# Performance work log

Hardware: AMD Instinct MI355X
Metric: run time of the kernel (lower is better)

Reference implementation:

```python
"""Two layers of a hybrid decoder trunk with parallel gated token-mixer branches.

Each layer: h = RMSNorm_pre(x); one combined input projection h @ w_in whose columns are
partitioned among three mixers (MoBA block-sparse attention with partial rotary, short
gated convolution, stick-breaking attention) plus three D_MODEL-wide merge gates. Each
branch output is multiplied by its own SiLU gate path, projected to D_MODEL, and the
branches are merged by per-channel sigmoid gates; one output projection follows.
Sandwich norm: x <- x + RMSNorm_post(out).

Inputs: x (BATCH, SEQ, D_MODEL) float32 plus per-layer parameters stacked on a leading
DEPTH axis. Output: (BATCH, SEQ, D_MODEL).
"""
import jax, jax.numpy as jnp
from jax import lax

D_MODEL = 4096
BATCH = 2
SEQ = 4096
DEPTH = 2

HEAD_DIM = 128
BRANCH_WIDTH = D_MODEL // 2
N_HEADS_A = BRANCH_WIDTH // HEAD_DIM
N_HEADS_C = BRANCH_WIDTH // HEAD_DIM
MOBA_BLOCK = 256
MOBA_TOPK = 3
Q_BLOCK = 128
ROPE_THETA = 500000.0
ROPE_DIM = HEAD_DIM // 4
CONV_WIDTH = 3
N_BRANCHES = 3
RMS_EPS = 1e-6
IN_COLS = 12 * BRANCH_WIDTH + N_BRANCHES * D_MODEL


def rms_norm(x, g):
    xf = x.astype(jnp.float32)
    y = xf * lax.rsqrt(jnp.mean(xf * xf, axis=-1, keepdims=True) + RMS_EPS)
    return (y * g.astype(jnp.float32)).astype(x.dtype)


def split_heads(t, n_heads):
    b, s, _ = t.shape
    return t.reshape(b, s, n_heads, HEAD_DIM).transpose(0, 2, 1, 3)


def merge_heads(t):
    b, h, s, d = t.shape
    return t.transpose(0, 2, 1, 3).reshape(b, s, h * d)


def partial_rope(x, pos):
    half = ROPE_DIM // 2
    inv_freq = ROPE_THETA ** (-jnp.arange(half, dtype=jnp.float32) / half)
    ang = pos.astype(jnp.float32)[:, None] * inv_freq[None, :]
    cos = jnp.cos(ang).astype(x.dtype)
    sin = jnp.sin(ang).astype(x.dtype)
    x1 = x[..., :half]
    x2 = x[..., half:ROPE_DIM]
    rest = x[..., ROPE_DIM:]
    return jnp.concatenate([x1 * cos - x2 * sin, x2 * cos + x1 * sin, rest], axis=-1)


def moba_attention(q, k, v):
    '''MoBA: per-query top-k past key blocks (scored by q . mean(k)) plus own causal block.'''
    b, h, s, d = q.shape
    n_blk = -(-s // MOBA_BLOCK)
    s_pad = n_blk * MOBA_BLOCK
    pad = ((0, 0), (0, 0), (0, s_pad - s), (0, 0))
    q = jnp.pad(q, pad)
    k = jnp.pad(k, pad)
    v = jnp.pad(v, pad)
    scale = d ** -0.5
    qf = q.reshape(b * h, s_pad, d)
    kb = k.reshape(b * h, n_blk, MOBA_BLOCK, d)
    vb = v.reshape(b * h, n_blk, MOBA_BLOCK, d)
    k_mean = jnp.mean(kb.astype(jnp.float32), axis=2)
    gate = jnp.einsum('nsd,nbd->nsb', qf.astype(jnp.float32), k_mean)
    q_blk = jnp.arange(s_pad) // MOBA_BLOCK
    past = jnp.arange(n_blk)[None, :] < q_blk[:, None]
    gate = jnp.where(past[None], gate, -jnp.inf)
    n_sel = min(MOBA_TOPK, n_blk)
    _, sel = lax.top_k(gate, n_sel)
    sel_ok = sel < q_blk[None, :, None]
    n_chunks = s_pad // Q_BLOCK
    bh_ids = jnp.repeat(jnp.arange(b * h), n_chunks)
    c_ids = jnp.tile(jnp.arange(n_chunks), b * h)

    def one_chunk(ids):
        bh, c = ids
        start = c * Q_BLOCK
        qc = lax.dynamic_slice_in_dim(qf[bh], start, Q_BLOCK, 0)
        idx = lax.dynamic_slice_in_dim(sel[bh], start, Q_BLOCK, 0)
        ok = lax.dynamic_slice_in_dim(sel_ok[bh], start, Q_BLOCK, 0)
        k_sel = kb[bh, idx]
        v_sel = vb[bh, idx]
        own = start // MOBA_BLOCK
        k_own = kb[bh, own]
        v_own = vb[bh, own]
        s_sel = jnp.einsum('qd,qnkd->qnk', qc, k_sel).astype(jnp.float32) * scale
        s_sel = jnp.where(ok[:, :, None], s_sel, -jnp.inf).reshape(Q_BLOCK, n_sel * MOBA_BLOCK)
        q_pos = start + jnp.arange(Q_BLOCK)
        k_pos = own * MOBA_BLOCK + jnp.arange(MOBA_BLOCK)
        s_own = jnp.einsum('qd,kd->qk', qc, k_own).astype(jnp.float32) * scale
        s_own = jnp.where(k_pos[None, :] <= q_pos[:, None], s_own, -jnp.inf)
        p = jax.nn.softmax(jnp.concatenate([s_sel, s_own], axis=-1), axis=-1).astype(v.dtype)
        p_sel = p[:, :n_sel * MOBA_BLOCK].reshape(Q_BLOCK, n_sel, MOBA_BLOCK)
        p_own = p[:, n_sel * MOBA_BLOCK:]
        return jnp.einsum('qnk,qnkd->qd', p_sel, v_sel) + jnp.einsum('qk,kd->qd', p_own, v_own)

    out = lax.map(one_chunk, (bh_ids, c_ids))
    return out.reshape(b, h, s_pad, d)[:, :, :s]


def stick_breaking_attention(q, k, v):
    '''A[t,s] = sigmoid(z_ts) * prod_{s<j<t} (1 - sigmoid(z_tj)), strictly causal, no positions.'''
    b, h, s, d = q.shape
    n_blocks = s // Q_BLOCK
    scale = d ** -0.5
    k_pos = jnp.arange(s)
    qb = q.reshape(b, h, n_blocks, Q_BLOCK, d).transpose(2, 0, 1, 3, 4)

    def one_block(args):
        q_blk, i = args
        z = jnp.einsum('bhqd,bhkd->bhqk', q_blk, k).astype(jnp.float32) * scale
        q_pos = i * Q_BLOCK + jnp.arange(Q_BLOCK)
        causal = k_pos[None, :] < q_pos[:, None]
        log_keep = jnp.where(causal, jax.nn.log_sigmoid(-z), 0.0)
        later = lax.cumsum(log_keep, axis=log_keep.ndim - 1, reverse=True) - log_keep
        a = jnp.where(causal, jnp.exp(jax.nn.log_sigmoid(z) + later), 0.0).astype(v.dtype)
        return jnp.einsum('bhqk,bhkd->bhqd', a, v)

    out = lax.map(one_block, (qb, jnp.arange(n_blocks)))
    return out.transpose(1, 2, 0, 3, 4).reshape(b, h, s, d)


def short_conv_mixer(b_gate, c_gate, u, conv_w):
    xc = c_gate * u
    w = xc.shape[-1]
    y = lax.conv_general_dilated(
        xc, conv_w[:, None, :].astype(xc.dtype), window_strides=(1,),
        padding=[(CONV_WIDTH - 1, 0)], dimension_numbers=('NWC', 'WIO', 'NWC'),
        feature_group_count=w)
    return b_gate * y


def hybrid_layer(x, pre_g, post_g, w_in, b_merge, conv_w, p_a, p_b, p_c, w_o):
    b, s, _ = x.shape
    h = rms_norm(x, pre_g)
    proj = jnp.einsum('bsd,dc->bsc', h, w_in)
    cuts = [BRANCH_WIDTH * i for i in range(1, 13)]
    (aq, ak, av, az, bb, bc, bx, bz, cq, ck, cv, cz, g) = jnp.split(proj, cuts, axis=-1)
    pos = jnp.arange(s)
    qa = partial_rope(split_heads(aq, N_HEADS_A), pos)
    ka = partial_rope(split_heads(ak, N_HEADS_A), pos)
    o_a = merge_heads(moba_attention(qa, ka, split_heads(av, N_HEADS_A))) * jax.nn.silu(az)
    o_b = short_conv_mixer(bb, bc, bx, conv_w) * jax.nn.silu(bz)
    o_c = merge_heads(stick_breaking_attention(
        split_heads(cq, N_HEADS_C), split_heads(ck, N_HEADS_C), split_heads(cv, N_HEADS_C))) * jax.nn.silu(cz)
    gates = jax.nn.sigmoid((g + b_merge).reshape(b, s, N_BRANCHES, D_MODEL))
    y = (gates[:, :, 0] * jnp.einsum('bsw,wd->bsd', o_a, p_a)
         + gates[:, :, 1] * jnp.einsum('bsw,wd->bsd', o_b, p_b)
         + gates[:, :, 2] * jnp.einsum('bsw,wd->bsd', o_c, p_c))
    out = jnp.einsum('bsd,de->bse', y, w_o)
    return x + rms_norm(out, post_g)


def setup_inputs(seed: int = 0) -> dict:
    key = jax.random.key(seed)
    ks = jax.random.split(key, 10)
    f32 = jnp.float32
    x = jax.random.normal(ks[0], (BATCH, SEQ, D_MODEL), f32)
    pre_norm_gain = 1.0 + 0.05 * jax.random.normal(ks[1], (DEPTH, D_MODEL), f32)
    post_norm_gain = 1.0 + 0.05 * jax.random.normal(ks[2], (DEPTH, D_MODEL), f32)
    w_in = jax.random.normal(ks[3], (DEPTH, D_MODEL, IN_COLS), f32) * D_MODEL ** -0.5
    b_merge_gate = 0.01 * jax.random.normal(ks[4], (DEPTH, N_BRANCHES * D_MODEL), f32)
    conv_w = jax.random.normal(ks[5], (DEPTH, CONV_WIDTH, BRANCH_WIDTH), f32) * CONV_WIDTH ** -0.5
    w_branch_a = jax.random.normal(ks[6], (DEPTH, BRANCH_WIDTH, D_MODEL), f32) * BRANCH_WIDTH ** -0.5
    w_branch_b = jax.random.normal(ks[7], (DEPTH, BRANCH_WIDTH, D_MODEL), f32) * BRANCH_WIDTH ** -0.5
    w_branch_c = jax.random.normal(ks[8], (DEPTH, BRANCH_WIDTH, D_MODEL), f32) * BRANCH_WIDTH ** -0.5
    w_out = jax.random.normal(ks[9], (DEPTH, D_MODEL, D_MODEL), f32) * D_MODEL ** -0.5
    return {'x': x, 'pre_norm_gain': pre_norm_gain, 'post_norm_gain': post_norm_gain,
            'w_in': w_in, 'b_merge_gate': b_merge_gate, 'conv_w': conv_w,
            'w_branch_a': w_branch_a, 'w_branch_b': w_branch_b, 'w_branch_c': w_branch_c,
            'w_out': w_out}


def reference(x, pre_norm_gain, post_norm_gain, w_in, b_merge_gate, conv_w,
              w_branch_a, w_branch_b, w_branch_c, w_out):
    for layer in range(DEPTH):
        x = hybrid_layer(x, pre_norm_gain[layer], post_norm_gain[layer], w_in[layer],
                         b_merge_gate[layer], conv_w[layer], w_branch_a[layer],
                         w_branch_b[layer], w_branch_c[layer], w_out[layer])
    return x
```

## Files before the change

### kernel.hip

```cpp
#include <hip/hip_runtime.h>
#include <cstdio>
#include <cstdint>
#define LAS __attribute__((address_space(3)))
#define GAS __attribute__((address_space(1)))
__device__ __forceinline__ int mk_lane() { int l; asm volatile("v_mbcnt_lo_u32_b32 %0, -1, 0\n\tv_mbcnt_hi_u32_b32 %0, -1, %0" : "=v"(l)); return l; }
namespace pg8 {
#define PG8_LAS __attribute__((address_space(3)))
typedef unsigned short bf16_t;
typedef short bf16x8 __attribute__((ext_vector_type(8)));
typedef float f32x4 __attribute__((ext_vector_type(4)));
typedef unsigned u32x4 __attribute__((ext_vector_type(4)));
typedef int i32x4 __attribute__((ext_vector_type(4)));
constexpr int BM = 256, BK = 64, HALF = 128, HTB = HALF * BK * 2  , STAGE_BYTES = 8 * HTB, NXCD = 8, WGM = 4;

__host__ __device__ __forceinline__ int lds_byte(int r, int c) { const int st = (r >> 4) * 2 + (c >> 5), rr = r & 15, cc = c & 31, ob = rr * 64 + cc * 2; return st * 1024 + (ob ^ (((ob >> 9) & 1) << 5)); }
__host__ __device__ __forceinline__ void stage_rc(int b, int& R, int& C) { const int st = b / 1024, sb = b % 1024, swz = sb ^ (((sb >> 9) & 1) << 5); R = (st >> 1) * 16 + swz / 64; C = (st & 1) * 32 + (swz % 64) / 2; }
__host__ __device__ __forceinline__ int perm32(int rho) { const int n = rho >> 4, i = rho & 15; return 8 * (i >> 2) + 4 * n + (i & 3); }

struct Unit { int pm, pn; };
struct Gemm { const bf16_t* A; const bf16_t* Bt; int M, N, K, pad; };

struct StaticOrder {
    int nM, nN, nwg, G, c;
    __host__ __device__ void init(int M, int N, int G_, int c_) { nM = M / BM; nN = N / BM; nwg = nM * nN; G = G_; c = c_; }
// ... 83 lines not shown
            PG8_LDA(At, 0, 1); PG8_STAGE(PG8_SB(0, 0), b2, voffB); PG8_STAGE(PG8_SB(0, 1), b2 + hstep, voffB);
            PG8_WAIT_V(6); PG8_WAIT_L(0); PG8_BAR; PG8_MMA(1, 0, At, B0); PG8_SCHED; PG8_STAGE(PG8_SA(0, 0), a2, voffA); PG8_SCHED; PG8_MMA(1, 1, At, B1); PG8_BAR; PG8_SCHED;
#else
            PG8_LDA(At, 0, 1); PG8_STAGE(PG8_SB(0, 0), b2, voffB); PG8_STAGE(PG8_SB(0, 1), b2 + hstep, voffB); PG8_STAGE(PG8_SA(0, 0), a2, voffA);
            PG8_WAIT_V(8); PG8_WAIT_L(0); PG8_BAR; PG8_MMA(1, 0, At, B0); PG8_MMA(1, 1, At, B1); PG8_BAR; PG8_SCHED;
#endif
            PG8_LDB(B0, 1, 0); PG8_LDB(B1, 1, 1); PG8_SCHED; PG8_LDA(At, 1, 0); PG8_STAGE(PG8_SA(0, 1), a2 + hstep, voffA);
            PG8_WAIT_V(8); PG8_WAIT_L(0); PG8_BAR; PG8_MMA(0, 0, At, B0); PG8_MMA(0, 1, At, B1); PG8_BAR; PG8_SCHED;
#if PG8_SPLIT
            PG8_LDA(At, 1, 1); PG8_STAGE(PG8_SB(1, 0), b3, voffB); PG8_STAGE(PG8_SB(1, 1), b3 + hstep, voffB);
            PG8_WAIT_V(6); PG8_WAIT_L(0); PG8_BAR; PG8_MMA(1, 0, At, B0); PG8_SCHED; PG8_STAGE(PG8_SA(1, 0), a3, voffA); PG8_SCHED; PG8_MMA(1, 1, At, B1); PG8_BAR; PG8_SCHED;
#else
            PG8_LDA(At, 1, 1); PG8_STAGE(PG8_SB(1, 0), b3, voffB); PG8_STAGE(PG8_SB(1, 1), b3 + hstep, voffB); PG8_STAGE(PG8_SA(1, 0), a3, voffA);
            PG8_WAIT_V(8); PG8_WAIT_L(0); PG8_BAR; PG8_MMA(1, 0, At, B0); PG8_MMA(1, 1, At, B1); PG8_BAR; PG8_SCHED;
#endif
            } else {
            PG8_LDB(B0, 0, 0); PG8_SCHED; PG8_LDA(At, 0, 0); PG8_STAGE(PG8_SA(1, 1), a1 + hstep, voffA);
            PG8_WAIT_L(8); PG8_BAR; PG8_WAIT_L(0); PG8_MMA(0, 0, At, B0); PG8_BAR; PG8_SCHED;
            PG8_LDB(B1, 0, 1); PG8_STAGE(PG8_SB(0, 0), b2, voffB);
            PG8_BAR; PG8_WAIT_L(0); PG8_MMA(0, 1, At, B1); PG8_BAR;
            PG8_LDA(At, 0, 1); PG8_STAGE(PG8_SA(0, 0), a2, voffA);
            PG8_BAR; PG8_WAIT_L(0); PG8_MMA(1, 0, At, B0); PG8_BAR; PG8_SCHED;
            PG8_STAGE(PG8_SB(0, 1), b2 + hstep, voffB);
            PG8_WAIT_V(6); PG8_BAR; PG8_MMA(1, 1, At, B1); PG8_BAR;
            PG8_LDB(B0, 1, 0); PG8_SCHED; PG8_LDA(At, 1, 0); PG8_STAGE(PG8_SA(0, 1), a2 + hstep, voffA);
            PG8_WAIT_L(8); PG8_BAR; PG8_WAIT_L(0); PG8_MMA(0, 0, At, B0); PG8_BAR; PG8_SCHED;
            PG8_LDB(B1, 1, 1); PG8_STAGE(PG8_SB(1, 0), b3, voffB);
            PG8_BAR; PG8_WAIT_L(0); PG8_MMA(0, 1, At, B1); PG8_BAR;
            PG8_LDA(At, 1, 1); PG8_STAGE(PG8_SA(1, 0), a3, voffA);
            PG8_BAR; PG8_WAIT_L(0); PG8_MMA(1, 0, At, B0); PG8_BAR; PG8_SCHED;
            PG8_STAGE(PG8_SB(1, 1), b3 + hstep, voffB);
            PG8_WAIT_V(6); PG8_BAR; PG8_MMA(1, 1, At, B1); PG8_BAR;
            }
        }
        if constexpr (ALIGN_EPI) { if (wr == 0) PG8_BAR; }
        if constexpr (!Epi::AFTER_DRAIN) { E(acc, cur, wr, wc, fr, fq); S.done(cur); }
        if (!has_next) break;
        if (!Epi::keep(cur)) {
#pragma unroll
        for (int a = 0; a < 2; ++a)
#pragma unroll
            for (int b = 0; b < 2; ++b)
#pragma unroll
                for (int m = 0; m < 4; ++m)
#pragma unroll
                    for (int n = 0; n < 2; ++n) acc[a][b][m][n] = (f32x4){0.f, 0.f, 0.f, 0.f};
        }
        cur = nxt; cA = nA; cB = nB; ++ui;
        if constexpr (ALIGN_EPI) { if (wr == 1) PG8_BAR; }
    }
    PG8_WAIT_V(0);
    if constexpr (!ALIGN_EPI) { if (wr == 0) PG8_BAR; }
    PG8_BAR;
    if constexpr (Epi::AFTER_DRAIN) { E.fused(acc, cur, wr, wc, fr, fq, lds, wid, lane); S.done(cur); }
#undef PG8_SA
#undef PG8_SB
#undef PG8_STAGE
#undef PG8_LDA
#undef PG8_LDB
#undef PG8_MMA
#undef PG8_WAIT_V
#undef PG8_WAIT_L
#undef PG8_BAR
#undef PG8_SCHED
}
}
#define XB_TMO      128
#define XB_XCNT(j)  (256  + 64 * (j))
#define XB_XSUB(j)  (1280 + 64 * (j))
#define XB_XGEN(j)  (2304 + 64 * (j))
#define XB_TOP      3328
#define XB_TOPGEN   3392
#define XCD_BAR_WORDS 3456
#define XB_SPIN_CAP (1u << 18)

__device__ __forceinline__ unsigned xb_ld(unsigned* p)              { return __hip_atomic_load(p, __ATOMIC_RELAXED, __HIP_MEMORY_SCOPE_AGENT); }
__device__ __forceinline__ unsigned xb_add(unsigned* p, unsigned v) { return __hip_atomic_fetch_add(p, v, __ATOMIC_RELAXED, __HIP_MEMORY_SCOPE_AGENT); }
__device__ __forceinline__ unsigned xb_xcc_id() { return (unsigned)__builtin_amdgcn_s_getreg((3 << 11) | 20) & 0xFu; }
#define XB_SPIN(cond, bar) do { unsigned _sp = 0; while (cond) { __builtin_amdgcn_s_sleep(1); \
    if ((++_sp & 255u) == 0u) { if (xb_ld(&(bar)[XB_TMO])) break; if (_sp > XB_SPIN_CAP) { atomicAdd(&(bar)[XB_TMO], 1u); break; } } } } while (0)

struct XcdBarrier {
    unsigned* bar; unsigned x;
    volatile LAS unsigned* st;
};

__device__ __forceinline__ XcdBarrier xcd_barrier_post(unsigned* bar, volatile LAS unsigned* st) {
    XcdBarrier b; b.bar = bar; b.x = xb_xcc_id(); b.st = st;
    if (threadIdx.x == 0) (void)xb_add(&bar[XB_XCNT(b.x)], 1u);
    return b;
}
__device__ __forceinline__ void xcd_barrier_complete(unsigned* bar, unsigned x, unsigned& nloc, unsigned& nx) {
    const unsigned G = gridDim.x * gridDim.y * gridDim.z;
    unsigned sum, cnt, mine, sp = 0u;
    for (;;) {
        sum = 0u; cnt = 0u; mine = 0u;
#pragma unroll
        for (unsigned j = 0; j < 16; ++j) { const unsigned c = xb_ld(&bar[XB_XCNT(j)]); sum += c; cnt += (c > 0u) ? 1u : 0u; mine = (j == x) ? c : mine; }
        if (sum == G) break;
        __builtin_amdgcn_s_sleep(1);
        if ((++sp & 255u) == 0u) { if (xb_ld(&bar[XB_TMO])) break; if (sp > XB_SPIN_CAP) { atomicAdd(&bar[XB_TMO], 1u); break; } }
    }
    nloc = mine > 0u ? mine : 1u; nx = cnt > 0u ? cnt : 1u;
}

__device__ __forceinline__ void xcd_barrier(const XcdBarrier& b) {
    asm volatile("s_waitcnt vmcnt(0)" ::: "memory");
    __syncthreads();
    if (threadIdx.x == 0) {
        unsigned* bar = b.bar;
        __builtin_amdgcn_s_waitcnt(0);
        unsigned nloc = b.st[0], nx = b.st[1];
        if (nloc == 0u) { xcd_barrier_complete(bar, b.x, nloc, nx); b.st[0] = nloc; b.st[1] = nx; }
        const unsigned old = xb_add(&bar[XB_XSUB(b.x)], 1u);
        const unsigned gen = old / nloc;
        if (old + 1u == (gen + 1u) * nloc) {
            __builtin_amdgcn_fence(__ATOMIC_RELEASE, "agent");
            asm volatile("s_waitcnt vmcnt(0)" ::: "memory");
            const unsigned og = xb_add(&bar[XB_TOP], 1u);
            const unsigned tg = og / nx;
            if (og + 1u == (tg + 1u) * nx) xb_add(&bar[XB_TOPGEN], 1u);
            else XB_SPIN(xb_ld(&bar[XB_TOPGEN]) == tg, bar);
            __builtin_amdgcn_fence(__ATOMIC_ACQUIRE, "agent");
            xb_add(&bar[XB_XGEN(b.x)], 1u);
            asm volatile("s_waitcnt vmcnt(0)" ::: "memory");
        } else {
            XB_SPIN(xb_ld(&bar[XB_XGEN(b.x)]) == gen, bar);
            __builtin_amdgcn_fence(__ATOMIC_ACQUIRE, "agent");
            asm volatile("s_waitcnt vmcnt(0)" ::: "memory");
        }
    }
    __syncthreads();
}

typedef unsigned short bf16;
typedef float f32x4 __attribute__((ext_vector_type(4)));
typedef unsigned u32x4 __attribute__((ext_vector_type(4)));
typedef unsigned u32x2 __attribute__((ext_vector_type(2)));
typedef GAS unsigned gu32;
#define RLX_AGENT __ATOMIC_RELAXED, __HIP_MEMORY_SCOPE_AGENT
constexpr int DM = 4096, SEQ = 4096, NB = 2, M = NB * SEQ, BW = 2048, NH = 16, HD = 128, INC = 36864, DEPTH = 2;
constexpr int NT18 = 18;
constexpr float RMS_EPS = 1e-6f, ATT_SCALE = 0.08838834764831845f;
constexpr size_t MiB = 1u << 20;
constexpr size_t WS_CTL = 0, CTL_ZERO_BYTES = 32768, WS_ROPE = 1 * MiB, WS_KMEAN = 2 * MiB, WS_KM = 3 * MiB, WS_WIN = 4 * MiB, WIN_BYTES = 288 * MiB, WS_WBR = WS_WIN + 2 * WIN_BYTES, WBR_BYTES = 48 * MiB,
                 WS_WO = WS_WBR + 2 * WBR_BYTES, WO_BYTES = 32 * MiB, WS_H = WS_WO + 2 * WO_BYTES, WS_T = WS_H + 64 * MiB, T_BYTES = 32 * MiB, WS_OBR = WS_T + NT18 * T_BYTES,
                 WS_X1 = WS_OBR + 96 * MiB, WS_Y = WS_X1 + 64 * MiB, WS_OUT = WS_Y + 64 * MiB, WS_H8 = WS_OUT + 64 * MiB, WS_Y8 = WS_H8 + 32 * MiB, WS_END = WS_Y8 + 32 * MiB;
constexpr int NGATE = INC - 4 * BW, NPROJ = 4 * BW;
constexpr size_t W8_OFF = 128 * MiB;
constexpr size_t TE = (size_t)M * BW;
constexpr int CW_TMO = 0, CW_QCLAIM = 64, CW_XID = 1024, CW_GRP = 1536, CW_BAR = 4096;
constexpr int NWAVES = 8;
constexpr int RING_BYTES = 131072, LDS_BYTES = 147456, MISC_OFF = LDS_BYTES - 256;
constexpr int PH_PER_LAYER = 7, N_PHASES = 1 + DEPTH * PH_PER_LAYER;
#ifndef MK_PER_PHASE
#define MK_PER_PHASE 0
#endif

__device__ __forceinline__ float bf2f(unsigned short b) { return __uint_as_float(((unsigned)b) << 16); }
__device__ __forceinline__ unsigned f2bf(float f) { unsigned u = __float_as_uint(f); return (u + 0x7fffu + ((u >> 16) & 1u)) >> 16; }
__device__ __forceinline__ unsigned pk2(float lo, float hi) { return f2bf(lo) | (f2bf(hi) << 16); }
template <int X> __device__ __forceinline__ float swz_xor(float v) { return __uint_as_float((unsigned)__builtin_amdgcn_ds_swizzle((int)__float_as_uint(v), (X << 10) | 0x1f)); }
__device__ __forceinline__ float wave_sum(float v) {
    v += swz_xor<1>(v); v += swz_xor<2>(v); v += swz_xor<4>(v); v += swz_xor<8>(v); v += swz_xor<16>(v);
    auto rr = __builtin_amdgcn_permlane32_swap(__float_as_uint(v), __float_as_uint(v), false, false); return __uint_as_float(rr[0]) + __uint_as_float(rr[1]);
}
__device__ __forceinline__ float sigmoidf_(float z) { return __builtin_amdgcn_rcpf(1.0f + __builtin_amdgcn_exp2f(z * -1.4426950408889634f)); }
__device__ __forceinline__ float siluf_(float z) { return z * __builtin_amdgcn_rcpf(1.0f + __builtin_amdgcn_exp2f(z * -1.4426950408889634f)); }
__device__ __forceinline__ void unpack8(const u32x4 w, float (&f)[8]) {
    f[0] = __uint_as_float(w.x << 16); f[1] = __uint_as_float(w.x & 0xffff0000u); f[2] = __uint_as_float(w.y << 16); f[3] = __uint_as_float(w.y & 0xffff0000u);
    f[4] = __uint_as_float(w.z << 16); f[5] = __uint_as_float(w.z & 0xffff0000u); f[6] = __uint_as_float(w.w << 16); f[7] = __uint_as_float(w.w & 0xffff0000u); }
__device__ __forceinline__ void ld8(const bf16* p, float (&f)[8]) { unpack8(*(const u32x4*)p, f); }

namespace pg8 {
template <bool I8> struct EpiProjT {
    static constexpr bool PERM = true, AFTER_DRAIN = false; static __device__ __forceinline__ bool keep(const Unit&) { return false; }
    bf16_t* T; const float* rope; const float* bias; const float* sa; const float* sb; int all8;
    static __device__ __forceinline__ f32x4 dq(const f32x4& a, float sr, const f32x4& sc) { if (!I8) return a; const i32x4 c = __builtin_bit_cast(i32x4, a); f32x4 r;
#pragma unroll
        for (int e = 0; e < 4; ++e) r[e] = (float)c[e] * (sr * sc[e]);
        return r; }
    __device__ __forceinline__ void operator()(const f32x4 (&acc)[2][2][4][2], const Unit& u, int wr, int wc, int fr, int fq) const {
        { const int l_ = mk_lane(); fr = l_ & 15; fq = l_ >> 4; }
        const int up = I8 ? (all8 ? INC / BM - 1 : NGATE / BM - 1) - u.pn : u.pn;
        const int pn = !I8 ? up + 32 : all8 ? (u.pn < 48 ? u.pn + 96 : (u.pn < 112 ? u.pn - 16 : u.pn - 112)) : (up < 32 ? up : up + 32);
        const int row0 = u.pm * BM + wr * 64 + fr, t = pn >> 3, colt = (pn & 7) * BM;
        bf16_t* base = T + (size_t)t * TE; const int col0 = colt + wc * 32 + 8 * fq;
        const int mode = (t < 2) ? (wc == 0 ? 1 : 0) : ((t >= 4 && t < 8) ? 4 : ((t == 3 || t == 11) ? 2 : (t >= 12 ? 3 : 0)));
        f32x4 sbv[2][2]; float sav[2][4];
#pragma unroll
        for (int bj = 0; bj < 2; ++bj)
#pragma unroll
            for (int n = 0; n < 2; ++n) sbv[bj][n] = I8 ? *(const f32x4*)(sb + u.pn * BM + wc * 32 + 8 * fq + bj * HALF + 4 * n) : (f32x4){1.f, 1.f, 1.f, 1.f};
#pragma unroll
        for (int ai = 0; ai < 2; ++ai)
#pragma unroll
            for (int m = 0; m < 4; ++m) sav[ai][m] = I8 ? sa[row0 + ai * HALF + m * 16] : 1.f;
        if (I8) { asm volatile("s_waitcnt vmcnt(0)" ::: "memory");
#pragma unroll
            for (int bj = 0; bj < 2; ++bj)
#pragma unroll
                for (int n = 0; n < 2; ++n) asm volatile("" : "+v"(sbv[bj][n])); }
#define ACCV(ai_, bj_, m_, n_) dq(acc[ai_][bj_][m_][n_], sav[ai_][m_], sbv[bj_][n_])
#define EPI_STORE8(rowp_, v0_, v1_) do { u32x4 w_; w_.x = cvt_pk_bf16((v0_)[0], (v0_)[1]); w_.y = cvt_pk_bf16((v0_)[2], (v0_)[3]); w_.z = cvt_pk_bf16((v1_)[0], (v1_)[1]); w_.w = cvt_pk_bf16((v1_)[2], (v1_)[3]); *(u32x4*)(rowp_) = w_; } while (0)
        if (mode == 1) {
            const float sg = (fq < 2) ? -1.f : 1.f; f32x4 csn[4];
            { const f32x4* tp = (const f32x4*)(rope + ((size_t)(row0 & (SEQ - 1)) * 16 + 8 * (fq & 1)) * 2); csn[0] = tp[0]; csn[1] = tp[1]; csn[2] = tp[2]; csn[3] = tp[3]; }
#pragma unroll
            for (int ai = 0; ai < 2; ++ai)
#pragma unroll
                for (int m = 0; m < 4; ++m) { const int row = row0 + ai * HALF + m * 16; bf16_t* rowp = base + (size_t)row * BW + col0;
                    f32x4 cs[2][2]; cs[0][0] = csn[0]; cs[0][1] = csn[1]; cs[1][0] = csn[2]; cs[1][1] = csn[3];
                    if (ai * 4 + m < 7) { const int rown = row0 + ((ai * 4 + m + 1) >> 2) * HALF + ((ai * 4 + m + 1) & 3) * 16;
                        const f32x4* tp = (const f32x4*)(rope + ((size_t)(rown & (SEQ - 1)) * 16 + 8 * (fq & 1)) * 2); csn[0] = tp[0]; csn[1] = tp[1]; csn[2] = tp[2]; csn[3] = tp[3]; }
#pragma unroll
                    for (int bj = 0; bj < 2; ++bj) { f32x4 v[2];
#pragma unroll
                        for (int n = 0; n < 2; ++n) { f32x4 a = ACCV(ai, bj, m, n); f32x4 p;
#pragma unroll
                            for (int e = 0; e < 4; ++e) { auto rr = __builtin_amdgcn_permlane32_swap(__float_as_uint(a[e]), __float_as_uint(a[e]), false, false); p[e] = __uint_as_float(fq >= 2 ? rr[0] : rr[1]); }
                            a[0] = a[0] * cs[n][0][0] + sg * p[0] * cs[n][0][1]; a[1] = a[1] * cs[n][0][2] + sg * p[1] * cs[n][0][3];
                            a[2] = a[2] * cs[n][1][0] + sg * p[2] * cs[n][1][1]; a[3] = a[3] * cs[n][1][2] + sg * p[3] * cs[n][1][3]; v[n] = a; }
                        EPI_STORE8(rowp + bj * HALF, v[0], v[1]); } }
        } else if (mode == 4) {
            bf16_t* dst = T + (size_t)((wc < 2) ? 5 : 4) * TE + (pn - 32) * 64 + 32 * (wc & 1) + 8 * fq;
#pragma unroll
            for (int ai = 0; ai < 2; ++ai)
#pragma unroll
                for (int m = 0; m < 4; ++m) { f32x4 v[2];
#pragma unroll
                    for (int n = 0; n < 2; ++n) { const f32x4 a = ACCV(ai, 0, m, n); f32x4 b = ACCV(ai, 1, m, n);
                        if (wc >= 2) { b[0] = siluf_(b[0]); b[1] = siluf_(b[1]); b[2] = siluf_(b[2]); b[3] = siluf_(b[3]); }
                        v[n] = a * b; }
                    EPI_STORE8(dst + (size_t)(row0 + ai * HALF + m * 16) * BW, v[0], v[1]); }
// ... 513 lines not shown
        RESC(alB); __syncthreads();
        SBAR(); QKT(pA0, pA1, K_lds);
        STEP2(pB0, pB1, alB, SB); SBAR();
        SLOAD(SE, KEY0(j + 1 + SD < NT ? j + 1 + SD : j)); SBAR();
        pv_d0(o, vb0 + SHM_V, pa0, pa1, pa2, pa3); STEP1(pA0, pA1, alA, SA, j + 1);
        __syncthreads(); SWAIT(); SWRITE(1, SO);
        RESC(alA); __syncthreads();
    }
    SBAR(); QKT(pB0, pB1, K_lds + SHM_K);
    STEP2(pA0, pA1, alA, SA); SBAR();
    pv_d0(o, vb0, pa0, pa1, pa2, pa3); STEP1(pB0, pB1, alB, SB, NT - 1);
    __syncthreads(); RESC(alB);
    STEP2(pB0, pB1, alB, SB); SBAR();
    pv_d0(o, vb0 + SHM_V, pa0, pa1, pa2, pa3);
    asm volatile("s_waitcnt vmcnt(0)" ::: "memory");
    float rli[16];
    if (MODE == 0) { if (hi == 0) wsl[r32] = l_reg; asm volatile("s_waitcnt lgkmcnt(0)" ::: "memory");
#pragma unroll
        for (int r = 0; r < 16; ++r) rli[r] = __builtin_amdgcn_rcpf(wsl[crow(r, hi)]); }
    else {
#pragma unroll
        for (int r = 0; r < 16; ++r) rli[r] = 1.f; }
    __syncthreads();
    store_o_tile(o, rli, T.Z, T.O, (rowbase + i0 + wid * 32) * BW + h * HD, lds, wid, lane, r32, hi);
    __syncthreads();
#undef SLOAD
#undef SWRITE
#undef SWAIT
#undef KEY0
#undef STEP1
#undef STEP2
#undef RESC
#undef QKT
}

__device__ __forceinline__ void sb_unit(const MixTensors& T, int b, int h, int qb, LAS char* lds, const int wave_s) {
    const int lane = mk_lane(), wid = wave_s, tid = wid * 64 + lane, r32 = lane & 31, hi = lane >> 5;
    LAS char* V_lds = lds + OFF_V; LAS char* K_lds = lds + OFF_K; LAS int* dn = (LAS int*)(lds + OFF_WS);
    const size_t rowbase = (size_t)b * SEQ; const int i0 = qb * 256, qrow = i0 + wid * 32 + r32;
    const bf16* Kh = T.K + rowbase * BW + h * HD; const bf16* Vh = T.V + rowbase * BW + h * HD;
    bf16x8 qr[8];
    { const bf16* Qw = T.Q + (rowbase + qrow) * BW + h * HD + hi * 8;
#pragma unroll
      for (int d0 = 0; d0 < 8; ++d0) qr[d0] = *(const bf16x8*)(Qw + d0 * 16); }
    const int sr = tid >> 4, sc = (tid & 15) * 8, vst0 = v_st(sr, sc), vst1 = v_st(32 + sr, sc);
    const int vb0 = (int)(unsigned)(uintptr_t)V_lds + v_rd_base(lane);
    if (tid < 16) dn[tid] = 0;
    bf16x8 vs0, vs1, ks0, ks1;
#define SLOAD(k0) do { vs0 = *(const bf16x8*)(Vh + (size_t)((k0) + sr) * BW + sc); vs1 = *(const bf16x8*)(Vh + (size_t)((k0) + 32 + sr) * BW + sc); \
    ks0 = *(const bf16x8*)(Kh + (size_t)((k0) + sr) * BW + sc); ks1 = *(const bf16x8*)(Kh + (size_t)((k0) + 32 + sr) * BW + sc); } while (0)
#define SWRITE(bf) do { *(LAS bf16x8*)(V_lds + (bf) * SHM_V + vst0) = vs0; *(LAS bf16x8*)(V_lds + (bf) * SHM_V + vst1) = vs1; \
    *(LAS bf16x8*)(K_lds + (bf) * SHM_K + KSWZ(sr, sc * 2)) = ks0; *(LAS bf16x8*)(K_lds + (bf) * SHM_K + KSWZ(32 + sr, sc * 2)) = ks1; } while (0)
    const int NT = 4 * (qb + 1);
    float carry = 0.f; f32x16 o[4] = {}; bool wdone = false;
    SLOAD(64 * (NT - 1)); SWRITE(0); __syncthreads();
    for (int j = 0; j < NT; ++j) {
        const int bf = j & 1, key0 = 64 * (NT - 1 - j);
        if (j + 1 < NT) SLOAD(key0 - 64);
        if (!wdone && key0 < i0 + wid * 32 + 32) {
            f32x16 p0, p1; float S[8]; bf16x8 pa0, pa1, pa2, pa3;
            qkt(p0, p1, K_lds + bf * SHM_K, qr, r32, hi);
            if (key0 + 63 >= i0 + wid * 32) sb_part1<true>(p0, p1, S, qrow - key0 - 1, hi); else sb_part1<false>(p0, p1, S, 0, hi);
            sb_part2(p0, p1, S, carry, hi, pa0, pa1, pa2, pa3);
            pv_d0(o, vb0 + bf * SHM_V, pa0, pa1, pa2, pa3);
            wdone = __all(carry < -160.f);
        }
        if (lane == 0) dn[bf * 8 + wid] = wdone ? 1 : 0;
        if (j + 1 < NT) SWRITE(bf ^ 1);
        __syncthreads();
        if (__all(dn[bf * 8 + (lane & 7)] != 0)) break;
    }
    { float one16[16];
#pragma unroll
      for (int r = 0; r < 16; ++r) one16[r] = 1.f;
      store_o_tile(o, one16, T.Z, T.O, (rowbase + i0 + wid * 32) * BW + h * HD, lds, wid, lane, r32, hi); }
    __syncthreads();
#undef SLOAD
#undef SWRITE
}
#undef KSWZ
#undef SBAR
}

__device__ __forceinline__ void group_barrier(gu32* cnt, int local, unsigned* bar, int wave, unsigned target = 8u) {
    asm volatile("s_waitcnt vmcnt(0)" ::: "memory");
    __syncthreads();
    if (wave == 0) { if (mk_lane() == 0) {
        if (!local) { __builtin_amdgcn_fence(__ATOMIC_RELEASE, "agent"); asm volatile("s_waitcnt vmcnt(0)" ::: "memory"); }
        (void)xb_add((unsigned*)cnt, 1u);
        XB_SPIN(xb_ld((unsigned*)cnt) < target, bar);
        __builtin_amdgcn_fence(__ATOMIC_ACQUIRE, "agent"); asm volatile("s_waitcnt vmcnt(0)" ::: "memory"); } }
    __syncthreads();
}
struct Args { const float* in[10]; float* out; unsigned char* ws; int ph_lo, ph_hi; };
__global__ void __launch_bounds__(NWAVES * 64, 2) mk_fwd(Args args) {
    extern __shared__ __attribute__((aligned(16))) unsigned char lds[];
    LAS unsigned char* L = (LAS unsigned char*)lds;
    volatile LAS unsigned* MISC = (volatile LAS unsigned*)(L + MISC_OFF);
    const int wave_s = __builtin_amdgcn_readfirstlane(threadIdx.x >> 6);
    const int G = gridDim.x, NGW = G * NWAVES; const size_t NGT = (size_t)G * NWAVES * 64;
#define PHASE_IDS() const int lane = mk_lane(), wave = wave_s, tid = wave * 64 + lane, gw = blockIdx.x * NWAVES + wave; const size_t gt = (size_t)blockIdx.x * (NWAVES * 64) + tid; (void)lane; (void)gw; (void)gt
    unsigned char* ws = args.ws; gu32* ctl = (gu32*)(ws + WS_CTL);
    const float* x = args.in[0]; const float* pre_g = args.in[1]; const float* post_g = args.in[2]; const float* w_in = args.in[3]; const float* b_merge = args.in[4];
    const float* conv_w = args.in[5]; const float* w_out = args.in[9]; float* out = args.out;
    float2* rope = (float2*)(ws + WS_ROPE); bf16* KM = (bf16*)(ws + WS_KM); bf16* H = (bf16*)(ws + WS_H); bf16* T = (bf16*)(ws + WS_T); bf16* OBR = (bf16*)(ws + WS_OBR);
    bf16* Y = (bf16*)(ws + WS_Y); bf16* OUTB = (bf16*)(ws + WS_OUT); unsigned char* H8 = ws + WS_H8; float* SBv = (float*)(ws + WS_KMEAN); float* SAv = SBv + NGATE + INC; float* SBO = SAv + M; float* SAY = SBO + DM; unsigned char* Y8 = ws + WS_Y8;
    for (int u = threadIdx.x; u < (LDS_BYTES - RING_BYTES) / 4; u += NWAVES * 64) ((LAS unsigned*)(L + RING_BYTES))[u] = 0u;
    __syncthreads();
    XcdBarrier bar; bar.bar = (unsigned*)(ctl + CW_BAR); bar.x = 0; bar.st = nullptr;
    if (!MK_PER_PHASE) bar = xcd_barrier_post((unsigned*)(ctl + CW_BAR), MISC + 8);
    if (threadIdx.x == 0) __hip_atomic_store(ctl + CW_XID + blockIdx.x, xb_xcc_id() + 1u, RLX_AGENT);
#define GRID_BAR(seam) do { if (MK_PER_PHASE) { if (threadIdx.x == 0) __hip_atomic_store(ctl + CW_TMO, 0xBADBA0u | (unsigned)(seam), RLX_AGENT); } else { xcd_barrier(bar); } } while (0)
    const int lo = args.ph_lo, hi = args.ph_hi;
#define IN(k) (lo <= (k) && (k) < hi)
#define BOTH(k) (IN(k) && IN((k) + 1))

    if (IN(0)) { PHASE_IDS();
        LAS float* scr = (LAS float*)(L + wave * 16384);
        constexpr int I_IN = (DM / 64) * (NPROJ / 32), I_BR = (BW / 64) * (DM / 32), I_O = (DM / 64) * (DM / 32), I_L = 3 * I_BR, NB8 = NGATE / 32, NBA = INC / 32, NBO = DM / 32;
        for (;;) { LAS int* clm = (LAS int*)(L + 13312);
            if (tid == 0) *clm = (int)__hip_atomic_fetch_add(ctl + CW_QCLAIM, 1u, RLX_AGENT);
            __syncthreads(); const int cb = *clm; if (cb >= NB8 + NBA + NBO) break;
            if (cb < NB8) { const int n0 = 32 * cb, ns = n0 < 4 * BW ? n0 : n0 + 4 * BW;
                const int r8 = (NGATE / 256 - 1 - (n0 >> 8)) * 256 + (n0 & 255);
                quant_block(w_in, INC, ns, ws + WS_WIN + W8_OFF + (size_t)r8 * DM, SBv + r8, L, wave, lane); }
            else if (cb < NB8 + NBA) { const int n0 = 32 * (cb - NB8), nd = remap_conv_col(n0);
                const int o8 = nd >> 8, r8 = (o8 < 32 ? o8 + 112 : (o8 < 96 ? o8 + 16 : o8 - 96)) * 256 + (nd & 255);
                quant_block(w_in + (size_t)DM * INC, INC, n0, ws + WS_WIN + WIN_BYTES + W8_OFF + (size_t)r8 * DM, SBv + NGATE + r8, L, wave, lane); }
            else { const int n0 = 32 * (cb - NB8 - NBA);
                quant_block(w_out + (size_t)DM * DM, DM, n0, ws + WS_WO + WO_BYTES + (size_t)n0 * DM, SBO + n0, L, wave, lane); } }
        for (;;) { int c0 = 0; if (lane == 0) c0 = (int)__hip_atomic_fetch_add(ctl + CW_QCLAIM + 1, 1u, RLX_AGENT);
          c0 = __builtin_amdgcn_readfirstlane(c0) * 16; if (c0 >= I_IN + I_O + DEPTH * I_L) break;
          for (int it = c0; it < c0 + 16; ++it) {
            if (it < I_IN) { transpose_item<true>(w_in, DM, INC, (bf16*)(ws + WS_WIN), scr, (it / (NPROJ / 32)) * (INC / 32) + (4 * BW / 32) + it % (NPROJ / 32), lane); continue; }
            if (it < I_IN + I_O) { transpose_item(w_out, DM, DM, (bf16*)(ws + WS_WO), scr, it - I_IN, lane); continue; }
            const int Lr = (it - I_IN - I_O) / I_L, r = (it - I_IN - I_O) - Lr * I_L, i = r / I_BR;
            transpose_item((i == 0 ? args.in[6] : (i == 1 ? args.in[7] : args.in[8])) + (size_t)Lr * BW * DM, BW, DM, (bf16*)(ws + WS_WBR + Lr * WBR_BYTES) + (size_t)i * DM * BW, scr, r - i * I_BR, lane); } }
        for (size_t i = gt; i < (size_t)SEQ * 16; i += NGT) rope_entry(rope, (int)i);
        for (;;) { int m0 = 0; if (lane == 0) m0 = (int)__hip_atomic_fetch_add(ctl + CW_QCLAIM + 3, 1u, RLX_AGENT);
            m0 = __builtin_amdgcn_readfirstlane(m0) * 2; if (m0 >= M) break;
            for (int m = m0; m < m0 + 2; ++m) rmsnorm_row_bf16(x + (size_t)m * DM, pre_g, H + (size_t)m * DM, H8 + (size_t)m * DM, SAv + m, lane); }
        if (BOTH(0)) GRID_BAR(0);
    }
    int grp = 0, grp_local = 0, xcd_local = 0; const int gpm = 4 * ((int)blockIdx.x & 7) + (((int)blockIdx.x >> 3) & 3), gmi = (int)blockIdx.x >> 5;
    if (!MK_PER_PHASE && G == 256) { const unsigned my = xb_ld((unsigned*)(ctl + CW_XID + blockIdx.x)); int same = 1;
#pragma unroll
        for (int q = 0; q < 8; ++q) same &= (xb_ld((unsigned*)(ctl + CW_XID + (blockIdx.x & 7) + 8 * (((blockIdx.x >> 3) & 3) + 4 * q))) == my) ? 1 : 0;
        grp = 1; grp_local = __builtin_amdgcn_readfirstlane(same);
        int samex = 1;
        for (int q = 0; q < 32; ++q) samex &= (xb_ld((unsigned*)(ctl + CW_XID + (blockIdx.x & 7) + 8 * q)) == my) ? 1 : 0;
        xcd_local = __builtin_amdgcn_readfirstlane(samex); }
#define SEAM_BAR(gs_, seam_) do { if (grp) group_barrier(ctl + CW_GRP + ((gs_) * 32 + gpm) * 8, grp_local, (unsigned*)(ctl + CW_BAR), wave_s); else GRID_BAR(seam_); } while (0)
#define MY_ROWS(m_, ...) do { if (grp) { for (int i_ = 0; i_ < 4; ++i_) { const int m_ = 256 * gpm + 32 * gmi + 4 * wave + i_; __VA_ARGS__; } } else { for (int m_ = gw; m_ < M; m_ += NGW) { __VA_ARGS__; } } } while (0)
    for (int Lr = 0; Lr < DEPTH; ++Lr) {
        const int pb = 1 + Lr * PH_PER_LAYER; const float* xc = Lr == 0 ? x : out;
        if (IN(pb + 0)) {
            if (Lr == 0) { pg8::Gemm g{H, (const bf16*)(ws + WS_WIN) + (size_t)4 * BW * DM, M, NPROJ, DM, 0}; pg8::StaticOrder S; S.init(M, NPROJ, G, (int)blockIdx.x);
              pg8::EpiProjT<false> E{T, (const float*)rope, b_merge, SAv, SBv, 0};
              pg8::gemm_phase<pg8::EpiProjT<false>, pg8::StaticOrder, true, true>(L, g, S, E, wave_s); }
            { const int N8 = Lr == 0 ? NGATE : INC;
              pg8::Gemm g{(const bf16*)H8, (const bf16*)(ws + WS_WIN + Lr * WIN_BYTES + W8_OFF), M, N8, DM / 2, 0}; pg8::ProjOrder S; S.init(M, N8, G, (int)blockIdx.x, T + TE, KM, (LAS float*)(L + RING_BYTES), Lr != 0, wave_s);
              pg8::EpiProjT<true> E{T, (const float*)rope, b_merge + Lr * 3 * DM, SAv, SBv + Lr * NGATE, Lr != 0};
              pg8::gemm_phase<pg8::EpiProjT<true>, pg8::ProjOrder, true, true, true>(L, g, S, E, wave_s); }
            if (BOTH(pb + 0)) GRID_BAR(pb + 0);
        }
        if (IN(pb + 2)) {
            { const att::MixTensors TA{T + 0 * TE, T + 1 * TE, T + 2 * TE, T + 3 * TE, OBR + 0 * TE};
              for (int pi = blockIdx.x; pi < 256; pi += G) { const int bh = 4 * (pi & 7) + (pi >> 6), pr = (pi >> 3) & 7;
                  for (int u = 0; u < 2; ++u) att::mix_unit<0>(TA, KM + (size_t)bh * 32 * HD, bh >> 4, bh & 15, u ? pr : 15 - pr, (LAS char*)L, wave_s); } }
            { const att::MixTensors TC{T + 8 * TE, T + 9 * TE, T + 10 * TE, T + 11 * TE, OBR + 2 * TE};
              for (int pi = blockIdx.x; pi < 256; pi += G) { const int bh = 4 * (pi & 7) + (pi >> 6), pr = (pi >> 3) & 7;
                  for (int u = 0; u < 2; ++u) att::sb_unit(TC, bh >> 4, bh & 15, u ? pr : 15 - pr, (LAS char*)L, wave_s); } }
            { PHASE_IDS();
            const float* cw = conv_w + Lr * 3 * BW;
            for (int rb = blockIdx.x; rb < M / 32; rb += G) { const int R0 = rb * 32 + (tid >> 8) * 16, c = (tid & 255) * 8, t0 = R0 & (SEQ - 1);
                const f32x4 wa0 = *(const f32x4*)(cw + c), wa1 = *(const f32x4*)(cw + c + 4), wb0 = *(const f32x4*)(cw + BW + c), wb1 = *(const f32x4*)(cw + BW + c + 4), wc0 = *(const f32x4*)(cw + 2 * BW + c), wc1 = *(const f32x4*)(cw + 2 * BW + c + 4);
                const size_t base = (size_t)R0 * BW + c; float x1[8], x2[8];
                if (t0 != 0) { ld8(T + 5 * TE + base - BW, x1); ld8(T + 5 * TE + base - 2 * BW, x2); }
                else {
#pragma unroll
                    for (int e = 0; e < 8; ++e) { x1[e] = 0.f; x2[e] = 0.f; } }
#pragma unroll
                for (int h = 0; h < 2; ++h) { u32x4 gv[8], xv[8];
#pragma unroll
                    for (int r = 0; r < 8; ++r) { gv[r] = *(const u32x4*)(T + 4 * TE + base + (size_t)(8 * h + r) * BW); xv[r] = *(const u32x4*)(T + 5 * TE + base + (size_t)(8 * h + r) * BW); }
#pragma unroll
                    for (int r = 0; r < 8; ++r) { float gb[8], x0[8], o[8]; unpack8(gv[r], gb); unpack8(xv[r], x0);
#pragma unroll
                        for (int e = 0; e < 8; ++e) { const float w0 = e < 4 ? wa0[e & 3] : wa1[e & 3], w1 = e < 4 ? wb0[e & 3] : wb1[e & 3], w2 = e < 4 ? wc0[e & 3] : wc1[e & 3];
                            o[e] = gb[e] * (w0 * x2[e] + w1 * x1[e] + w2 * x0[e]); x2[e] = x1[e]; x1[e] = x0[e]; }
                        u32x4 w; w.x = pk2(o[0], o[1]); w.y = pk2(o[2], o[3]); w.z = pk2(o[4], o[5]); w.w = pk2(o[6], o[7]); *(u32x4*)(OBR + 1 * TE + base + (size_t)(8 * h + r) * BW) = w; } } }
            }
            if (BOTH(pb + 2)) GRID_BAR(pb + 2);
        }
        if (IN(pb + 3)) {
            pg8::Gemm g{OBR, (const bf16*)(ws + WS_WBR + Lr * WBR_BYTES), 3 * M, 3 * DM, BW, 0}; pg8::BranchOrder S; S.init(G, (int)blockIdx.x);
            pg8::EpiBranch E{T + 12 * TE, Y};
            pg8::gemm_phase<pg8::EpiBranch, pg8::BranchOrder, true, true>(L, g, S, E, wave_s);
            if (BOTH(pb + 3)) SEAM_BAR(3 * Lr + 0, pb + 3);
        }
        if (IN(pb + 4) && Lr == DEPTH - 1) { PHASE_IDS();
            MY_ROWS(m, yq_row(Y + (size_t)m * DM, Y8 + (size_t)m * DM, SAY + m, lane));
            if (BOTH(pb + 4)) SEAM_BAR(3 * Lr + 1, pb + 4);
        }
        if (IN(pb + 5)) {
            if (Lr < DEPTH - 1) { pg8::Gemm g{Y, (const bf16*)(ws + WS_WO + Lr * WO_BYTES), M, DM, DM, 0}; pg8::StaticOrder S; S.init(M, DM, G, (int)blockIdx.x);
                pg8::EpiBf16Plain E{OUTB, DM, 0};
                pg8::gemm_phase<pg8::EpiBf16Plain, pg8::StaticOrder, true, true>(L, g, S, E, wave_s); }
            else { pg8::Gemm g{(const bf16*)Y8, (const bf16*)(ws + WS_WO + Lr * WO_BYTES), M, DM, DM / 2, 0}; pg8::StaticOrder S; S.init(M, DM, G, (int)blockIdx.x);
                pg8::EpiOut8 E{OUTB, SAY, SBO};
                pg8::gemm_phase<pg8::EpiOut8, pg8::StaticOrder, true, true, true>(L, g, S, E, wave_s); }
            if (BOTH(pb + 5)) SEAM_BAR(Lr == 0 ? 1 : 5, pb + 5);
        }
        if (IN(pb + 6)) { PHASE_IDS();
            bf16* X1B = (bf16*)(ws + WS_X1);
            if (Lr + 1 < DEPTH) { MY_ROWS(m, final_row<false, true>(x + (size_t)m * DM, OUTB + (size_t)m * DM, post_g + Lr * DM, X1B + (size_t)m * DM, pre_g + (Lr + 1) * DM, (bf16*)nullptr  , H8 + (size_t)m * DM, SAv + m, lane)); }
            else { MY_ROWS(m, final_row<true, false>(X1B + (size_t)m * DM, OUTB + (size_t)m * DM, post_g + Lr * DM, out + (size_t)m * DM, nullptr, H + (size_t)m * DM, H8 + (size_t)m * DM, SAv + m, lane)); }
            if (BOTH(pb + 6)) { if (grp) group_barrier(ctl + CW_GRP + (2 * 32 + ((int)blockIdx.x & 7)) * 8, xcd_local, (unsigned*)(ctl + CW_BAR), wave_s, 32u); else GRID_BAR(pb + 6); }
        }
    }
#undef IN
#undef BOTH
}

extern "C" void kernel_launch(void* const* d_in, const int* in_sizes, int n_in, void* d_out, int out_size, void* d_ws, size_t ws_size, hipStream_t stream) {
    static int grid = 0;
    if (grid == 0) {
        if (n_in != 10 || in_sizes[0] != M * DM || out_size != M * DM || ws_size < WS_END) { fprintf(stderr, "kernel_launch: shape mismatch (n_in %d, in0 %d, out %d, ws %zu, need %zu)\n", n_in, n_in > 0 ? in_sizes[0] : -1, out_size, ws_size, (size_t)WS_END); grid = -1; return; }
        int dev = 0, cus = 0, per_cu = 0;
        if (hipGetDevice(&dev) != hipSuccess || hipDeviceGetAttribute(&cus, hipDeviceAttributeMultiprocessorCount, dev) != hipSuccess) { fprintf(stderr, "kernel_launch: device query failed\n"); grid = -1; return; }
        if (hipFuncSetAttribute((const void*)mk_fwd, hipFuncAttributeMaxDynamicSharedMemorySize, LDS_BYTES) != hipSuccess) { fprintf(stderr, "kernel_launch: hipFuncSetAttribute failed\n"); grid = -1; return; }
        if (hipOccupancyMaxActiveBlocksPerMultiprocessor(&per_cu, (const void*)mk_fwd, NWAVES * 64, LDS_BYTES) != hipSuccess || per_cu < 1) { fprintf(stderr, "kernel_launch: occupancy query says %d workgroups per CU\n", per_cu); }
        (void)hipGetLastError();
        grid = cus;
    }
    if (grid < 0) return;
    if (hipMemsetAsync((char*)d_ws + WS_CTL, 0, CTL_ZERO_BYTES, stream) != hipSuccess) { fprintf(stderr, "kernel_launch: memset failed\n"); return; }
    Args a{};
    for (int i = 0; i < 10; ++i) a.in[i] = (const float*)d_in[i];
    a.out = (float*)d_out; a.ws = (unsigned char*)d_ws;
#if MK_PER_PHASE
    for (int p = 0; p < N_PHASES; ++p) {
        a.ph_lo = p; a.ph_hi = p + 1; hipLaunchKernelGGL(mk_fwd, dim3(grid), dim3(NWAVES * 64), LDS_BYTES, stream, a); }
#else
    a.ph_lo = 0; a.ph_hi = N_PHASES; hipLaunchKernelGGL(mk_fwd, dim3(grid), dim3(NWAVES * 64), LDS_BYTES, stream, a);
#endif
    const hipError_t le = hipPeekAtLastError();
    if (le != hipSuccess) fprintf(stderr, "kernel_launch: launch failed: %s\n", hipGetErrorName(le));
}
```

Measured before the change: 4.604 ms.

## Split grid barriers into half-grid barriers and regroup row ownership per seam

Adds a second hierarchical barrier covering 128 workgroups, selected by blockIdx bit 2, and uses it instead of the full grid barrier after the input-projection and mixer phases when group mode is active. The conv rows are remapped so that each workgroup handles rows tied to its group index. The final-norm seam goes back to the generic 8-member group barrier in place of the 32-member per-XCD barrier. The aim is less barrier fan-in and waiting, but correctness now depends on every cross-phase dependency staying inside each half of the grid.

```diff
diff --git a/kernel.hip b/kernel.hip
--- a/kernel.hip
+++ b/kernel.hip
@@ -189,16 +189,17 @@
 
 struct XcdBarrier {
     unsigned* bar; unsigned x;
+    unsigned expect;
     volatile LAS unsigned* st;
 };
 
-__device__ __forceinline__ XcdBarrier xcd_barrier_post(unsigned* bar, volatile LAS unsigned* st) {
-    XcdBarrier b; b.bar = bar; b.x = xb_xcc_id(); b.st = st;
+__device__ __forceinline__ XcdBarrier xcd_barrier_post(unsigned* bar, volatile LAS unsigned* st, unsigned expect = 0u) {
+    XcdBarrier b; b.bar = bar; b.x = xb_xcc_id(); b.st = st; b.expect = expect;
     if (threadIdx.x == 0) (void)xb_add(&bar[XB_XCNT(b.x)], 1u);
     return b;
 }
-__device__ __forceinline__ void xcd_barrier_complete(unsigned* bar, unsigned x, unsigned& nloc, unsigned& nx) {
-    const unsigned G = gridDim.x * gridDim.y * gridDim.z;
+__device__ __forceinline__ void xcd_barrier_complete(unsigned* bar, unsigned x, unsigned& nloc, unsigned& nx, unsigned expect) {
+    const unsigned G = expect ? expect : gridDim.x * gridDim.y * gridDim.z;
     unsigned sum, cnt, mine, sp = 0u;
     for (;;) {
         sum = 0u; cnt = 0u; mine = 0u;
@@ -218,7 +219,7 @@
         unsigned* bar = b.bar;
         __builtin_amdgcn_s_waitcnt(0);
         unsigned nloc = b.st[0], nx = b.st[1];
-        if (nloc == 0u) { xcd_barrier_complete(bar, b.x, nloc, nx); b.st[0] = nloc; b.st[1] = nx; }
+        if (nloc == 0u) { xcd_barrier_complete(bar, b.x, nloc, nx, b.expect); b.st[0] = nloc; b.st[1] = nx; }
         const unsigned old = xb_add(&bar[XB_XSUB(b.x)], 1u);
         const unsigned gen = old / nloc;
         if (old + 1u == (gen + 1u) * nloc) {
@@ -250,13 +251,13 @@
 constexpr int NT18 = 18;
 constexpr float RMS_EPS = 1e-6f, ATT_SCALE = 0.08838834764831845f;
 constexpr size_t MiB = 1u << 20;
-constexpr size_t WS_CTL = 0, CTL_ZERO_BYTES = 32768, WS_ROPE = 1 * MiB, WS_KMEAN = 2 * MiB, WS_KM = 3 * MiB, WS_WIN = 4 * MiB, WIN_BYTES = 288 * MiB, WS_WBR = WS_WIN + 2 * WIN_BYTES, WBR_BYTES = 48 * MiB,
+constexpr size_t WS_CTL = 0, CTL_ZERO_BYTES = 65536, WS_ROPE = 1 * MiB, WS_KMEAN = 2 * MiB, WS_KM = 3 * MiB, WS_WIN = 4 * MiB, WIN_BYTES = 288 * MiB, WS_WBR = WS_WIN + 2 * WIN_BYTES, WBR_BYTES = 48 * MiB,
                  WS_WO = WS_WBR + 2 * WBR_BYTES, WO_BYTES = 32 * MiB, WS_H = WS_WO + 2 * WO_BYTES, WS_T = WS_H + 64 * MiB, T_BYTES = 32 * MiB, WS_OBR = WS_T + NT18 * T_BYTES,
                  WS_X1 = WS_OBR + 96 * MiB, WS_Y = WS_X1 + 64 * MiB, WS_OUT = WS_Y + 64 * MiB, WS_H8 = WS_OUT + 64 * MiB, WS_Y8 = WS_H8 + 32 * MiB, WS_END = WS_Y8 + 32 * MiB;
 constexpr int NGATE = INC - 4 * BW, NPROJ = 4 * BW;
 constexpr size_t W8_OFF = 128 * MiB;
 constexpr size_t TE = (size_t)M * BW;
-constexpr int CW_TMO = 0, CW_QCLAIM = 64, CW_XID = 1024, CW_GRP = 1536, CW_BAR = 4096;
+constexpr int CW_TMO = 0, CW_QCLAIM = 64, CW_XID = 1024, CW_GRP = 1536, CW_BAR = 4096, CW_BARH = 8192  ;
 constexpr int NWAVES = 8;
 constexpr int RING_BYTES = 131072, LDS_BYTES = 147456, MISC_OFF = LDS_BYTES - 256;
 constexpr int PH_PER_LAYER = 7, N_PHASES = 1 + DEPTH * PH_PER_LAYER;
@@ -936,13 +937,13 @@
 #undef SBAR
 }
 
-__device__ __forceinline__ void group_barrier(gu32* cnt, int local, unsigned* bar, int wave, unsigned target = 8u) {
+__device__ __forceinline__ void group_barrier(gu32* cnt, int local, unsigned* bar, int wave) {
     asm volatile("s_waitcnt vmcnt(0)" ::: "memory");
     __syncthreads();
     if (wave == 0) { if (mk_lane() == 0) {
         if (!local) { __builtin_amdgcn_fence(__ATOMIC_RELEASE, "agent"); asm volatile("s_waitcnt vmcnt(0)" ::: "memory"); }
         (void)xb_add((unsigned*)cnt, 1u);
-        XB_SPIN(xb_ld((unsigned*)cnt) < target, bar);
+        XB_SPIN(xb_ld((unsigned*)cnt) < 8u, bar);
         __builtin_amdgcn_fence(__ATOMIC_ACQUIRE, "agent"); asm volatile("s_waitcnt vmcnt(0)" ::: "memory"); } }
     __syncthreads();
 }
@@ -961,8 +962,10 @@
     bf16* Y = (bf16*)(ws + WS_Y); bf16* OUTB = (bf16*)(ws + WS_OUT); unsigned char* H8 = ws + WS_H8; float* SBv = (float*)(ws + WS_KMEAN); float* SAv = SBv + NGATE + INC; float* SBO = SAv + M; float* SAY = SBO + DM; unsigned char* Y8 = ws + WS_Y8;
     for (int u = threadIdx.x; u < (LDS_BYTES - RING_BYTES) / 4; u += NWAVES * 64) ((LAS unsigned*)(L + RING_BYTES))[u] = 0u;
     __syncthreads();
-    XcdBarrier bar; bar.bar = (unsigned*)(ctl + CW_BAR); bar.x = 0; bar.st = nullptr;
+    XcdBarrier bar; bar.bar = (unsigned*)(ctl + CW_BAR); bar.x = 0; bar.st = nullptr; bar.expect = 0u;
     if (!MK_PER_PHASE) bar = xcd_barrier_post((unsigned*)(ctl + CW_BAR), MISC + 8);
+    XcdBarrier barh = bar;
+    if (!MK_PER_PHASE && gridDim.x == 256) barh = xcd_barrier_post((unsigned*)(ctl + CW_BARH + (((int)blockIdx.x & 7) >> 2) * 4096), MISC + 10, 128u);
     if (threadIdx.x == 0) __hip_atomic_store(ctl + CW_XID + blockIdx.x, xb_xcc_id() + 1u, RLX_AGENT);
 #define GRID_BAR(seam) do { if (MK_PER_PHASE) { if (threadIdx.x == 0) __hip_atomic_store(ctl + CW_TMO, 0xBADBA0u | (unsigned)(seam), RLX_AGENT); } else { xcd_barrier(bar); } } while (0)
     const int lo = args.ph_lo, hi = args.ph_hi;
@@ -996,14 +999,11 @@
             for (int m = m0; m < m0 + 2; ++m) rmsnorm_row_bf16(x + (size_t)m * DM, pre_g, H + (size_t)m * DM, H8 + (size_t)m * DM, SAv + m, lane); }
         if (BOTH(0)) GRID_BAR(0);
     }
-    int grp = 0, grp_local = 0, xcd_local = 0; const int gpm = 4 * ((int)blockIdx.x & 7) + (((int)blockIdx.x >> 3) & 3), gmi = (int)blockIdx.x >> 5;
+    int grp = 0, grp_local = 0; const int gpm = 4 * ((int)blockIdx.x & 7) + (((int)blockIdx.x >> 3) & 3), gmi = (int)blockIdx.x >> 5;
     if (!MK_PER_PHASE && G == 256) { const unsigned my = xb_ld((unsigned*)(ctl + CW_XID + blockIdx.x)); int same = 1;
 #pragma unroll
         for (int q = 0; q < 8; ++q) same &= (xb_ld((unsigned*)(ctl + CW_XID + (blockIdx.x & 7) + 8 * (((blockIdx.x >> 3) & 3) + 4 * q))) == my) ? 1 : 0;
-        grp = 1; grp_local = __builtin_amdgcn_readfirstlane(same);
-        int samex = 1;
-        for (int q = 0; q < 32; ++q) samex &= (xb_ld((unsigned*)(ctl + CW_XID + (blockIdx.x & 7) + 8 * q)) == my) ? 1 : 0;
-        xcd_local = __builtin_amdgcn_readfirstlane(samex); }
+        grp = 1; grp_local = __builtin_amdgcn_readfirstlane(same); }
 #define SEAM_BAR(gs_, seam_) do { if (grp) group_barrier(ctl + CW_GRP + ((gs_) * 32 + gpm) * 8, grp_local, (unsigned*)(ctl + CW_BAR), wave_s); else GRID_BAR(seam_); } while (0)
 #define MY_ROWS(m_, ...) do { if (grp) { for (int i_ = 0; i_ < 4; ++i_) { const int m_ = 256 * gpm + 32 * gmi + 4 * wave + i_; __VA_ARGS__; } } else { for (int m_ = gw; m_ < M; m_ += NGW) { __VA_ARGS__; } } } while (0)
     for (int Lr = 0; Lr < DEPTH; ++Lr) {
@@ -1016,7 +1016,7 @@
               pg8::Gemm g{(const bf16*)H8, (const bf16*)(ws + WS_WIN + Lr * WIN_BYTES + W8_OFF), M, N8, DM / 2, 0}; pg8::ProjOrder S; S.init(M, N8, G, (int)blockIdx.x, T + TE, KM, (LAS float*)(L + RING_BYTES), Lr != 0, wave_s);
               pg8::EpiProjT<true> E{T, (const float*)rope, b_merge + Lr * 3 * DM, SAv, SBv + Lr * NGATE, Lr != 0};
               pg8::gemm_phase<pg8::EpiProjT<true>, pg8::ProjOrder, true, true, true>(L, g, S, E, wave_s); }
-            if (BOTH(pb + 0)) GRID_BAR(pb + 0);
+            if (BOTH(pb + 0)) { if (grp) xcd_barrier(barh); else GRID_BAR(pb + 0); }
         }
         if (IN(pb + 2)) {
             { const att::MixTensors TA{T + 0 * TE, T + 1 * TE, T + 2 * TE, T + 3 * TE, OBR + 0 * TE};
@@ -1027,7 +1027,8 @@
                   for (int u = 0; u < 2; ++u) att::sb_unit(TC, bh >> 4, bh & 15, u ? pr : 15 - pr, (LAS char*)L, wave_s); } }
             { PHASE_IDS();
             const float* cw = conv_w + Lr * 3 * BW;
-            for (int rb = blockIdx.x; rb < M / 32; rb += G) { const int R0 = rb * 32 + (tid >> 8) * 16, c = (tid & 255) * 8, t0 = R0 & (SEQ - 1);
+            for (int rb0 = blockIdx.x; rb0 < M / 32; rb0 += G) { const int rb = grp ? gpm * 8 + gmi : rb0;
+                const int R0 = rb * 32 + (tid >> 8) * 16, c = (tid & 255) * 8, t0 = R0 & (SEQ - 1);
                 const f32x4 wa0 = *(const f32x4*)(cw + c), wa1 = *(const f32x4*)(cw + c + 4), wb0 = *(const f32x4*)(cw + BW + c), wb1 = *(const f32x4*)(cw + BW + c + 4), wc0 = *(const f32x4*)(cw + 2 * BW + c), wc1 = *(const f32x4*)(cw + 2 * BW + c + 4);
                 const size_t base = (size_t)R0 * BW + c; float x1[8], x2[8];
                 if (t0 != 0) { ld8(T + 5 * TE + base - BW, x1); ld8(T + 5 * TE + base - 2 * BW, x2); }
@@ -1045,7 +1046,7 @@
                             o[e] = gb[e] * (w0 * x2[e] + w1 * x1[e] + w2 * x0[e]); x2[e] = x1[e]; x1[e] = x0[e]; }
                         u32x4 w; w.x = pk2(o[0], o[1]); w.y = pk2(o[2], o[3]); w.z = pk2(o[4], o[5]); w.w = pk2(o[6], o[7]); *(u32x4*)(OBR + 1 * TE + base + (size_t)(8 * h + r) * BW) = w; } } }
             }
-            if (BOTH(pb + 2)) GRID_BAR(pb + 2);
+            if (BOTH(pb + 2)) { if (grp) xcd_barrier(barh); else GRID_BAR(pb + 2); }
         }
         if (IN(pb + 3)) {
             pg8::Gemm g{OBR, (const bf16*)(ws + WS_WBR + Lr * WBR_BYTES), 3 * M, 3 * DM, BW, 0}; pg8::BranchOrder S; S.init(G, (int)blockIdx.x);
@@ -1070,7 +1071,7 @@
             bf16* X1B = (bf16*)(ws + WS_X1);
             if (Lr + 1 < DEPTH) { MY_ROWS(m, final_row<false, true>(x + (size_t)m * DM, OUTB + (size_t)m * DM, post_g + Lr * DM, X1B + (size_t)m * DM, pre_g + (Lr + 1) * DM, (bf16*)nullptr  , H8 + (size_t)m * DM, SAv + m, lane)); }
             else { MY_ROWS(m, final_row<true, false>(X1B + (size_t)m * DM, OUTB + (size_t)m * DM, post_g + Lr * DM, out + (size_t)m * DM, nullptr, H + (size_t)m * DM, H8 + (size_t)m * DM, SAv + m, lane)); }
-            if (BOTH(pb + 6)) { if (grp) group_barrier(ctl + CW_GRP + (2 * 32 + ((int)blockIdx.x & 7)) * 8, xcd_local, (unsigned*)(ctl + CW_BAR), wave_s, 32u); else GRID_BAR(pb + 6); }
+            if (BOTH(pb + 6)) SEAM_BAR(2, pb + 6);
         }
     }
 #undef IN
```

New measurement: 4.553 ms, median of 2. About the same (-1.1%).
